# Kernel optimization log

Measured on AMD Instinct MI355X. Metric: run time of the kernel, lower is better.

## Reference

```python
"""Hybrid decoder trunk: DEPTH post-norm (DeepNorm) layers, each with
  (1) a parallel-head-group token mixer: one combined input projection whose columns are
      partitioned between a causal Conformer convolution group and a chunked gated linear
      attention (GLA) group; group outputs are concatenated and passed through one output
      projection,
  (2) 4-head cross-attention into 256 fixed memory tokens,
  (3) a dense SwiGLU FFN.
Each sub-layer: x <- LayerNorm(alpha * x + f(x)), alpha = (2*DEPTH)^(1/4).
Inputs: x (BATCH, SEQ, D_MODEL), mem (BATCH, 256, D_MODEL), per-layer weights stacked on a
leading DEPTH axis. Output: (BATCH, SEQ, D_MODEL).
"""
import math
import jax, jax.numpy as jnp
from jax import lax
import numpy as np

D_MODEL = 1024
BATCH = 4
SEQ = 8192
DEPTH = 4

D_MIX = D_MODEL
CONV_DIM = D_MIX // 2
CONV_WIDTH = 31
GLA_HEADS = 4
GLA_VAL_DIM = D_MIX // 2
GLA_HEAD_V = GLA_VAL_DIM // GLA_HEADS
GLA_KEY_DIM = GLA_VAL_DIM // 2
GLA_HEAD_K = GLA_KEY_DIM // GLA_HEADS
GATE_RANK = 16
GATE_TAU = 16.0
GLA_CHUNK = 64
IN_COLS = 2 * CONV_DIM + 2 * GLA_KEY_DIM + 2 * GLA_VAL_DIM + GATE_RANK
MEM_LEN = 256
X_HEADS = 4
X_HEAD_DIM = D_MODEL // X_HEADS
D_FF = int(math.ceil(8 * D_MODEL / 3 / 256) * 256)
DEEPNORM_ALPHA = (2 * DEPTH) ** 0.25
DEEPNORM_BETA = (8 * DEPTH) ** -0.25
LN_EPS = 1e-5


def layer_norm(x, g, b):
    xf = x.astype(jnp.float32)
    mu = jnp.mean(xf, axis=-1, keepdims=True)
    xc = xf - mu
    var = jnp.mean(xc * xc, axis=-1, keepdims=True)
    return (xc * lax.rsqrt(var + LN_EPS) * g.astype(jnp.float32) + b.astype(jnp.float32)).astype(x.dtype)


def rms_norm(x, g):
    xf = x.astype(jnp.float32)
    ms = jnp.mean(xf * xf, axis=-1, keepdims=True)
    return (xf * lax.rsqrt(ms + LN_EPS) * g.astype(jnp.float32)).astype(x.dtype)


def causal_depthwise_conv(u, w, b):
    c = u.shape[-1]
    y = lax.conv_general_dilated(
        u, w[:, None, :].astype(u.dtype), window_strides=(1,),
        padding=[(w.shape[0] - 1, 0)],
        dimension_numbers=("NWC", "WIO", "NWC"),
        feature_group_count=c)
    return y + b


def gla_chunked(q, k, v, log_a):
    """Causal gated linear attention, chunkwise form.
    q, k, log_a: (B, T, H, dk); v: (B, T, H, dv). Recurrence per head:
      S_t = diag(a_t) S_{t-1} + k_t^T v_t,  o_t = q_t S_t."""
    out_dtype = v.dtype
    bsz, t, h, dk = q.shape
    dv = v.shape[-1]
    n = t // GLA_CHUNK

    def to_chunks(z):
        return z.astype(jnp.float32).reshape(bsz, n, GLA_CHUNK, h, z.shape[-1]).transpose(0, 3, 1, 2, 4)

    qc = to_chunks(q) * (dk ** -0.5)
    kc, vc, gc = to_chunks(k), to_chunks(v), to_chunks(log_a)
    bcum = jnp.cumsum(gc, axis=3)
    b_last = bcum[:, :, :, -1:, :]
    qe = qc * jnp.exp(bcum)
    ke = kc * jnp.exp(-bcum)
    kd = kc * jnp.exp(b_last - bcum)
    causal = jnp.tril(jnp.ones((GLA_CHUNK, GLA_CHUNK), dtype=bool))
    att = jnp.einsum("bhncd,bhnsd->bhncs", qe, ke)
    att = jnp.where(causal, att, 0.0)
    o_intra = jnp.einsum("bhncs,bhnse->bhnce", att, vc)
    upd = jnp.einsum("bhncd,bhnce->bhnde", kd, vc)
    decay = jnp.exp(b_last[:, :, :, 0, :])

    def step(state, inp):
        dec, u = inp
        return dec[..., None] * state + u, state

    s0 = jnp.zeros((bsz, h, dk, dv), jnp.float32)
    _, s_prev = lax.scan(step, s0, (jnp.moveaxis(decay, 2, 0), jnp.moveaxis(upd, 2, 0)))
    s_prev = jnp.moveaxis(s_prev, 0, 2)
    o_inter = jnp.einsum("bhncd,bhnde->bhnce", qe, s_prev)
    o = (o_intra + o_inter).transpose(0, 2, 3, 1, 4).reshape(bsz, t, h, dv)
    return o.astype(out_dtype)


def hybrid_mixer(h, w_in, w_a2, b_a, conv_w, conv_b, conv_ln_g, conv_ln_b, gla_norm_g, w_out):
    bsz, t, _ = h.shape
    proj = h @ w_in
    cuts = np.cumsum([CONV_DIM, CONV_DIM, GLA_KEY_DIM, GLA_KEY_DIM, GLA_VAL_DIM, GLA_VAL_DIM]).tolist()
    c_a, c_g, q, k, v, r, a_low = jnp.split(proj, cuts, axis=-1)
    u = c_a * jax.nn.sigmoid(c_g)
    u = causal_depthwise_conv(u, conv_w, conv_b)
    u = jax.nn.silu(layer_norm(u, conv_ln_g, conv_ln_b))
    z = a_low @ w_a2 + b_a
    log_a = jax.nn.log_sigmoid(z.astype(jnp.float32)) / GATE_TAU
    heads = lambda y, d: y.reshape(bsz, t, GLA_HEADS, d)
    o = gla_chunked(heads(q, GLA_HEAD_K), heads(k, GLA_HEAD_K), heads(v, GLA_HEAD_V),
                    heads(log_a, GLA_HEAD_K))
    o = rms_norm(o, gla_norm_g) * jax.nn.silu(heads(r, GLA_HEAD_V))
    o = o.reshape(bsz, t, GLA_VAL_DIM)
    return jnp.concatenate([u, o], axis=-1) @ w_out


def memory_cross_attention(x, mem, w_q, w_kv, w_o):
    bsz, t, _ = x.shape
    q = (x @ w_q).reshape(bsz, t, X_HEADS, X_HEAD_DIM)
    kv = mem @ w_kv
    k, v = jnp.split(kv, 2, axis=-1)
    k = k.reshape(bsz, MEM_LEN, X_HEADS, X_HEAD_DIM)
    v = v.reshape(bsz, MEM_LEN, X_HEADS, X_HEAD_DIM)
    s = jnp.einsum("bthd,bmhd->bhtm", q.astype(jnp.float32), k.astype(jnp.float32)) * (X_HEAD_DIM ** -0.5)
    p = jax.nn.softmax(s, axis=-1).astype(v.dtype)
    o = jnp.einsum("bhtm,bmhd->bthd", p, v).reshape(bsz, t, D_MODEL)
    return o @ w_o


def swiglu(x, w_in, w_out):
    g, u = jnp.split(x @ w_in, 2, axis=-1)
    return (jax.nn.silu(g) * u) @ w_out


def setup_inputs(seed: int = 0) -> dict:
    key = jax.random.key(seed)
    ks = jax.random.split(key, 24)
    nrm = lambda k, shape, scale: jax.random.normal(k, shape, jnp.float32) * scale
    gain = lambda k, shape: 1.0 + nrm(k, shape, 0.02)
    L = DEPTH
    return {
        "x": nrm(ks[0], (BATCH, SEQ, D_MODEL), 1.0),
        "mem": nrm(ks[1], (BATCH, MEM_LEN, D_MODEL), 1.0),
        "ln0_g": gain(ks[2], (D_MODEL,)),
        "ln0_b": nrm(ks[3], (D_MODEL,), 0.02),
        "w_in": nrm(ks[4], (L, D_MODEL, IN_COLS), D_MODEL ** -0.5),
        "w_a2": nrm(ks[5], (L, GATE_RANK, GLA_KEY_DIM), GATE_RANK ** -0.5),
        "b_a": nrm(ks[6], (L, GLA_KEY_DIM), 0.01),
        "conv_w": nrm(ks[7], (L, CONV_WIDTH, CONV_DIM), CONV_WIDTH ** -0.5),
        "conv_b": nrm(ks[8], (L, CONV_DIM), 0.02),
        "conv_ln_g": gain(ks[9], (L, CONV_DIM)),
        "conv_ln_b": nrm(ks[10], (L, CONV_DIM), 0.02),
        "gla_norm_g": gain(ks[11], (L, GLA_HEAD_V)),
        "w_mix_out": nrm(ks[12], (L, D_MIX, D_MODEL), DEEPNORM_BETA * D_MIX ** -0.5),
        "ln1_g": gain(ks[13], (L, D_MODEL)),
        "ln1_b": nrm(ks[14], (L, D_MODEL), 0.02),
        "w_xq": nrm(ks[15], (L, D_MODEL, D_MODEL), D_MODEL ** -0.5),
        "w_xkv": jnp.concatenate([
            nrm(ks[16], (L, D_MODEL, D_MODEL), D_MODEL ** -0.5),
            nrm(jax.random.fold_in(ks[16], 1), (L, D_MODEL, D_MODEL), DEEPNORM_BETA * D_MODEL ** -0.5)], axis=-1),
        "w_xo": nrm(ks[17], (L, D_MODEL, D_MODEL), DEEPNORM_BETA * D_MODEL ** -0.5),
        "ln2_g": gain(ks[18], (L, D_MODEL)),
        "ln2_b": nrm(ks[19], (L, D_MODEL), 0.02),
        "w_ffn_in": nrm(ks[20], (L, D_MODEL, 2 * D_FF), D_MODEL ** -0.5),
        "w_ffn_out": nrm(ks[21], (L, D_FF, D_MODEL), DEEPNORM_BETA * D_FF ** -0.5),
        "ln3_g": gain(ks[22], (L, D_MODEL)),
        "ln3_b": nrm(ks[23], (L, D_MODEL), 0.02),
    }


def reference(x, mem, ln0_g, ln0_b, w_in, w_a2, b_a, conv_w, conv_b, conv_ln_g, conv_ln_b,
              gla_norm_g, w_mix_out, ln1_g, ln1_b, w_xq, w_xkv, w_xo, ln2_g, ln2_b,
              w_ffn_in, w_ffn_out, ln3_g, ln3_b):
    h = layer_norm(x, ln0_g, ln0_b)
    for l in range(DEPTH):
        mix = hybrid_mixer(h, w_in[l], w_a2[l], b_a[l], conv_w[l], conv_b[l], conv_ln_g[l],
                           conv_ln_b[l], gla_norm_g[l], w_mix_out[l])
        h = layer_norm(DEEPNORM_ALPHA * h + mix, ln1_g[l], ln1_b[l])
        xa = memory_cross_attention(h, mem, w_xq[l], w_xkv[l], w_xo[l])
        h = layer_norm(DEEPNORM_ALPHA * h + xa, ln2_g[l], ln2_b[l])
        ff = swiglu(h, w_ffn_in[l], w_ffn_out[l])
        h = layer_norm(DEEPNORM_ALPHA * h + ff, ln3_g[l], ln3_b[l])
    return h
```

## Files before the change

### kernel.hip

```cpp
#include <hip/hip_runtime.h>
#include <hip/hip_cooperative_groups.h>
#include <cstdio>
#include <cstdint>

typedef unsigned short bf16_t;
typedef unsigned u32x4 __attribute__((ext_vector_type(4)));
typedef float f32x4 __attribute__((ext_vector_type(4)));

constexpr int D = 1024, BATCH = 4, SEQ = 8192, DEPTH = 4, M = BATCH * SEQ;
constexpr int IN_COLS = 2576, PROJ_LD = 2560, MEM_LEN = 256, D_FF = 2816;
constexpr int C_CA = 0, C_CG = 512, C_Q = 1024, C_K = 1280, C_V = 1536, C_R = 2048, C_AL = 2560;
constexpr float LN_EPS = 1e-5f;
constexpr float ALPHA = 1.681792830507429f;

constexpr size_t MiB = 1u << 20;
constexpr size_t WS_CTL = 0;
constexpr size_t WS_K = 8 * MiB;
constexpr size_t WS_VT = 16 * MiB;
constexpr size_t WS_MEMB = 24 * MiB;
constexpr size_t WS_MEMP = 26 * MiB;
constexpr size_t WS_ALOW = 28 * MiB;
constexpr size_t WS_DEC = 29 * MiB;
constexpr size_t WS_CNT = 0;
constexpr size_t WS_CSP = 1 * MiB;
constexpr size_t WS_CS = 6 * MiB;
constexpr size_t WS_SLOTS = 30 * MiB;
constexpr size_t WS_MUR = 31 * MiB;
constexpr size_t WS_WT = 32 * MiB;
constexpr size_t WS_HB = 160 * MiB;
constexpr size_t WS_PROJ = 224 * MiB;
constexpr size_t WS_Q = 224 * MiB;
constexpr size_t WS_ACT = 224 * MiB;
constexpr size_t WS_UPD = 384 * MiB;
constexpr size_t WS_MIXIN = 448 * MiB;
constexpr size_t WS_END = 512 * MiB;

__host__ __device__ __forceinline__ int key_of_slot(int p) { const int e = p & 7, kg = (p >> 3) & 3; return (p & ~31) + 16 * (e >> 2) + 4 * kg + (e & 3); }
__host__ __device__ __forceinline__ int slot_of_key(int k) { const int w = k & 31; return (k & ~31) + 8 * ((w >> 2) & 3) + 4 * (w >> 4) + (w & 3); }

__device__ __forceinline__ float bf2f(bf16_t b) { return __uint_as_float(((unsigned)b) << 16); }
__device__ __forceinline__ bf16_t f2bf(float f) { unsigned u = __float_as_uint(f); return (bf16_t)((u + 0x7fffu + ((u >> 16) & 1u)) >> 16); }
__device__ __forceinline__ float ldf(const float* p) { return *p; }
__device__ __forceinline__ float ldf(const bf16_t* p) { return bf2f(*p); }
__device__ __forceinline__ float sigmoidf_(float x) { return 1.f / (1.f + __expf(-x)); }
__device__ __forceinline__ float siluf_(float x) { return x / (1.f + __expf(-x)); }
__device__ __forceinline__ float wave_sum(float v) {
#pragma unroll
    for (int o = 1; o < 64; o <<= 1) v += __shfl_xor(v, o);
    return v;
}
__device__ __forceinline__ float wave_max(float v) {
#pragma unroll
    for (int o = 1; o < 64; o <<= 1) v = fmaxf(v, __shfl_xor(v, o));
    return v;
}

namespace pg8 {
#define PG8_LAS __attribute__((address_space(3)))
typedef unsigned short bf16_t;
typedef short bf16x8 __attribute__((ext_vector_type(8)));
typedef float f32x4 __attribute__((ext_vector_type(4)));
typedef unsigned u32x4 __attribute__((ext_vector_type(4)));
constexpr int BM = 256, BK = 64, HALF = 128, HTB = HALF * BK * 2  , STAGE_BYTES = 8 * HTB, NXCD = 8, WGM = 8;

__host__ __device__ __forceinline__ int lds_byte(int r, int c) { const int st = (r >> 4) * 2 + (c >> 5), rr = r & 15, cc = c & 31, ob = rr * 64 + cc * 2; return st * 1024 + (ob ^ (((ob >> 9) & 1) << 5)); }
__host__ __device__ __forceinline__ void stage_rc(int b, int& R, int& C) { const int st = b / 1024, sb = b % 1024, swz = sb ^ (((sb >> 9) & 1) << 5); R = (st >> 1) * 16 + swz / 64; C = (st & 1) * 32 + (swz % 64) / 2; }
__host__ __device__ __forceinline__ int perm32(int rho) { const int n = rho >> 4, i = rho & 15; return 8 * (i >> 2) + 4 * n + (i & 3); }

struct Unit { int pm, pn; };
struct Gemm { const bf16_t* A; const bf16_t* Bt; int M, N, K; };

struct StaticOrder {
    int nM, nN, nwg, G, c;
    __host__ __device__ void init(int M, int N, int G_, int c_) { nM = M / BM; nN = N / BM; nwg = nM * nN; G = G_; c = c_; }
    __host__ __device__ bool next(int i, Unit& u) const {
        const long L = (long)i * G + c; if (L >= nwg) return false;
// ... 368 lines not shown
    const float mean = wave_sum(s) * (1.f / D); float s2 = 0.f;
#pragma unroll
    for (int j = 0; j < 4; ++j) { v[j] = v[j] - mean; s2 += (v[j].x * v[j].x + v[j].y * v[j].y) + (v[j].z * v[j].z + v[j].w * v[j].w); }
    const float rstd = rsqrtf(wave_sum(s2) * (1.f / D) + LN_EPS);
#pragma unroll
    for (int j = 0; j < 4; ++j) {
        const int c = (64 * j + lane) * 4;
        const f32x4 o = v[j] * rstd * *(const f32x4*)(g + c) + *(const f32x4*)(b + c);
        *((f32x4*)outf + 64 * j + lane) = o;
        *(unsigned long long*)(outb + c) = (unsigned long long)pk2(o.x, o.y) | ((unsigned long long)pk2(o.z, o.w) << 32);
    }
}


__device__ __forceinline__ void cvt_item_ln(const float* W, int K, int N, int k0, int n0, bf16_t* dst, LAS float* scr, int lane, const float* g, const float* b, float* csp, float* cbp) {
    float cs = 0.f, cb = 0.f;
#pragma unroll 8
    for (int i = 0; i < 32; ++i) { const int kk = 2 * i + (lane >> 5), n = n0 + (lane & 31); const float w = n < N ? W[(size_t)(k0 + kk) * N + n] : 0.f; const float wg = w * g[k0 + kk];
        scr[kk * 33 + (lane & 31)] = wg; cs += bf2f(f2bf(wg)); cb += b[k0 + kk] * w; }
    cs += __shfl_xor(cs, 32); cb += __shfl_xor(cb, 32);
    if (lane < 32) { csp[lane] = cs; cbp[lane] = cb; }
    LDS_WAIT(); asm volatile("" ::: "memory");
    const int c = lane & 7;
#pragma unroll
    for (int j = 0; j < 4; ++j) { const int n = (lane >> 3) + 8 * j; const LAS float* s = scr + (8 * c) * 33 + n;
        u32x4 o; o.x = pk2(s[0 * 33], s[1 * 33]); o.y = pk2(s[2 * 33], s[3 * 33]); o.z = pk2(s[4 * 33], s[5 * 33]); o.w = pk2(s[6 * 33], s[7 * 33]);
        *(u32x4*)(dst + (size_t)n * K + k0 + 8 * c) = o; }
    LDS_WAIT(); asm volatile("" ::: "memory");
}
__device__ __forceinline__ void x_row(const float* in, bf16_t* outb, float* mur, int lane) {
    const f32x4* xr = (const f32x4*)in + lane;
    f32x4 v[4]; float s = 0.f;
#pragma unroll
    for (int j = 0; j < 4; ++j) { v[j] = xr[64 * j]; s += (v[j].x + v[j].y) + (v[j].z + v[j].w);
        *(unsigned long long*)(outb + (64 * j + lane) * 4) = (unsigned long long)pk2(v[j].x, v[j].y) | ((unsigned long long)pk2(v[j].z, v[j].w) << 32); }
    const float mean = wave_sum(s) * (1.f / D); float s2 = 0.f;
#pragma unroll
    for (int j = 0; j < 4; ++j) { const f32x4 d = v[j] - mean; s2 += (d.x * d.x + d.y * d.y) + (d.z * d.z + d.w * d.w); }
    const float rstd = rsqrtf(wave_sum(s2) * (1.f / D) + LN_EPS);
    if (lane == 0) { mur[0] = mean; mur[1] = rstd; }
}
__device__ __forceinline__ void ln_row_f32(float* io, const float* g, const float* b, int lane) {
    f32x4* xr = (f32x4*)io + lane;
    f32x4 v[4]; float s = 0.f;
#pragma unroll
    for (int j = 0; j < 4; ++j) { v[j] = xr[64 * j]; s += (v[j].x + v[j].y) + (v[j].z + v[j].w); }
    const float mean = wave_sum(s) * (1.f / D); float s2 = 0.f;
#pragma unroll
    for (int j = 0; j < 4; ++j) { v[j] = v[j] - mean; s2 += (v[j].x * v[j].x + v[j].y * v[j].y) + (v[j].z * v[j].z + v[j].w * v[j].w); }
    const float rstd = rsqrtf(wave_sum(s2) * (1.f / D) + LN_EPS);
#pragma unroll
    for (int j = 0; j < 4; ++j) { const int c = (64 * j + lane) * 4; xr[64 * j] = v[j] * rstd * *(const f32x4*)(g + c) + *(const f32x4*)(b + c); }
}
typedef short bf16x8_t __attribute__((ext_vector_type(8)));
typedef unsigned u32x2_t __attribute__((ext_vector_type(2)));
__device__ __forceinline__ unsigned cvtpk(float lo, float hi) { unsigned r; asm volatile("v_cvt_pk_bf16_f32 %0, %1, %2" : "=v"(r) : "v"(lo), "v"(hi)); return r; }
__device__ __forceinline__ void att_stage(LAS unsigned char* lds, const bf16_t* src, int pitch, int tid) {
    const int r0 = tid >> 5, ch = tid & 31;
    const bf16_t* g0 = src + (size_t)r0 * pitch + ch * 8;
    LAS unsigned char* l0 = lds + r0 * 512 + ((ch ^ r0) << 4);
    u32x4 v[16];
#pragma unroll
    for (int x = 0; x < 16; ++x) v[x] = *(const u32x4*)(g0 + (size_t)(16 * x) * pitch);
#pragma unroll
    for (int x = 0; x < 16; ++x) *(LAS u32x4*)(l0 + x * 8192) = v[x];
}
__device__ __forceinline__ void att_phase(LAS unsigned char* lds, const bf16_t* Kl, const bf16_t* Vl, const bf16_t* Qb, bf16_t* Ob, int G, int tid) {
    for (int u = blockIdx.x; u < (M / 128) * 4; u += G) {
        asm volatile("" : "+v"(tid));
        const int lane = tid & 63, wave = __builtin_amdgcn_readfirstlane(tid >> 6), j = lane & 15, kg = lane >> 4;
        const int h = u & 3, pm = u >> 2, b = pm >> 6;
        att_stage(lds, Kl + (size_t)(b * 256) * 4096 + h * 256, 4096, tid);
        const bf16_t* qrow = Qb + (size_t)(pm * 128 + 16 * wave + j) * 1024 + h * 256;
        bf16_t* orow = Ob + (size_t)(pm * 128 + 16 * wave + j) * 1024 + h * 256;
        bf16x8_t qf[8];
#pragma unroll
        for (int s = 0; s < 8; ++s) qf[s] = *(const bf16x8_t*)(qrow + 32 * s + 8 * kg);
        __syncthreads();
        f32x4 acc[16];
#pragma unroll
        for (int kb = 0; kb < 16; ++kb) acc[kb] = (f32x4){0.f, 0.f, 0.f, 0.f};
        const LAS unsigned char* fbase = lds + j * 512;
#pragma unroll
        for (int s = 0; s < 8; ++s)
#pragma unroll
            for (int kb = 0; kb < 16; ++kb) { const bf16x8_t af = *(const LAS bf16x8_t*)(fbase + kb * 8192 + (((4 * s + kg) ^ j) << 4));
                acc[kb] = __builtin_amdgcn_mfma_f32_16x16x32_bf16(af, qf[s], acc[kb], 0, 0, 0); }
        float mx = acc[0][0];
#pragma unroll
        for (int kb = 0; kb < 16; ++kb) mx = fmaxf(fmaxf(mx, fmaxf(acc[kb][0], acc[kb][1])), fmaxf(acc[kb][2], acc[kb][3]));
        mx = fmaxf(mx, __shfl_xor(mx, 16)); mx = fmaxf(mx, __shfl_xor(mx, 32));
        const float cs = 0.0625f * 1.4426950408889634f, mxc = mx * cs; float sum = 0.f;
        bf16x8_t pf[8];
#pragma unroll
        for (int t = 0; t < 8; ++t) { f32x4 p0, p1;
#pragma unroll
            for (int e = 0; e < 4; ++e) { p0[e] = __builtin_amdgcn_exp2f(acc[2 * t][e] * cs - mxc); p1[e] = __builtin_amdgcn_exp2f(acc[2 * t + 1][e] * cs - mxc); }
            sum += (p0[0] + p0[1]) + (p0[2] + p0[3]) + (p1[0] + p1[1]) + (p1[2] + p1[3]);
            u32x4 w; w.x = cvtpk(p0[0], p0[1]); w.y = cvtpk(p0[2], p0[3]); w.z = cvtpk(p1[0], p1[1]); w.w = cvtpk(p1[2], p1[3]); pf[t] = __builtin_bit_cast(bf16x8_t, w); }
        sum += __shfl_xor(sum, 16); sum += __shfl_xor(sum, 32);
        const float inv = 1.f / sum;
        __syncthreads();
        att_stage(lds, Vl + (size_t)(h * 256) * 1024 + b * 256, 1024, tid);
        __syncthreads();
#pragma unroll
        for (int db = 0; db < 16; ++db) {
// ... 63 lines not shown
constexpr int GP = 72;
__device__ __forceinline__ int slot32(int c) { const int w = c & 15; return (c & ~15) + 8 * ((w >> 2) & 1) + (w & 3) + 4 * (w >> 3); }
__device__ __forceinline__ void gla_bcum(const bf16_t* ALOW, const float* wa2, const float* ba, int row0, int h, int lane, int wave, float (&bc)[8], float (&bl)[8]) {
    const u32x4 a0 = *(const u32x4*)(ALOW + (size_t)(row0 + lane) * 16), a1 = *(const u32x4*)(ALOW + (size_t)(row0 + lane) * 16 + 8);
    float al[16];
#pragma unroll
    for (int x = 0; x < 4; ++x) { al[2 * x] = __uint_as_float(a0[x] << 16); al[2 * x + 1] = __uint_as_float(a0[x] & 0xffff0000u); al[8 + 2 * x] = __uint_as_float(a1[x] << 16); al[8 + 2 * x + 1] = __uint_as_float(a1[x] & 0xffff0000u); }
#pragma unroll
    for (int x = 0; x < 8; ++x) { const int col = h * 64 + 8 * wave + x; float z = ba[col];
#pragma unroll
        for (int i = 0; i < 16; ++i) z += al[i] * wa2[i * 256 + col];
        float la = (fminf(z, 0.f) - log1pf(__expf(-fabsf(z)))) * (1.f / 16.f);
#pragma unroll
        for (int off = 1; off < 64; off <<= 1) { const float t = __shfl_up(la, off); if (lane >= off) la += t; }
        bc[x] = la; bl[x] = __shfl(la, 63); }
}
__device__ __forceinline__ void unpack8(const u32x4 v, float (&f)[8]) {
#pragma unroll
    for (int x = 0; x < 4; ++x) { f[2 * x] = __uint_as_float(v[x] << 16); f[2 * x + 1] = __uint_as_float(v[x] & 0xffff0000u); }
}
__device__ __forceinline__ void gla_g1_phase(LAS unsigned char* lds, const bf16_t* PROJ, const bf16_t* ALOW, const float* wa2, const float* ba, float* UPD, float* DEC, int G, int tid) {
    LAS bf16_t* KD = (LAS bf16_t*)lds; LAS bf16_t* VT = (LAS bf16_t*)(lds + 18432);
    for (int u = blockIdx.x; u < 2048; u += G) {
        asm volatile("" : "+v"(tid));
        const int lane = tid & 63, wave = __builtin_amdgcn_readfirstlane(tid >> 6);
        const int bh = u >> 7, n = u & 127, b = bh >> 2, h = bh & 3, row0 = b * SEQ + n * 64;
        float bc[8], bl[8];
        gla_bcum(ALOW, wa2, ba, row0, h, lane, wave, bc, bl);
        const bf16_t* pr = PROJ + (size_t)(row0 + lane) * PROJ_LD;
        float kf[8]; unpack8(*(const u32x4*)(pr + C_K + h * 64 + 8 * wave), kf);
#pragma unroll
        for (int x = 0; x < 8; ++x) KD[(8 * wave + x) * GP + lane] = f2bf(kf[x] * __expf(bl[x] - bc[x]));
        if (lane == 63) {
#pragma unroll
            for (int x = 0; x < 8; ++x) DEC[u * 64 + 8 * wave + x] = __expf(bl[x]); }
#pragma unroll
        for (int pc = 0; pc < 2; ++pc) { const int e0 = 64 * pc + 8 * wave; const u32x4 v = *(const u32x4*)(pr + C_V + h * 128 + e0);
#pragma unroll
            for (int x = 0; x < 4; ++x) { VT[(e0 + 2 * x) * GP + lane] = (bf16_t)(v[x] & 0xffffu); VT[(e0 + 2 * x + 1) * GP + lane] = (bf16_t)(v[x] >> 16); } }
        __syncthreads();
        const int eb = wave >> 1, dbk = wave & 1, i = lane & 31, kg = lane >> 5;
        f32x16_t acc;
#pragma unroll
        for (int r = 0; r < 16; ++r) acc[r] = 0.f;
#pragma unroll
        for (int s = 0; s < 4; ++s) { const bf16x8_t af = *(const LAS bf16x8_t*)(VT + (32 * eb + i) * GP + 16 * s + 8 * kg), bfr = *(const LAS bf16x8_t*)(KD + (32 * dbk + i) * GP + 16 * s + 8 * kg);
            acc = __builtin_amdgcn_mfma_f32_32x32x16_bf16(af, bfr, acc, 0, 0, 0); }
        float* up = UPD + ((size_t)u * 128 + 32 * eb + 4 * kg) * 64 + 32 * dbk + i;
#pragma unroll
        for (int r = 0; r < 16; ++r) up[((r & 3) + 8 * (r >> 2)) * 64] = acc[r];
        __syncthreads();
    }
}
__device__ __forceinline__ void gla_g2_phase(float* UPD, const float* DEC, int G, int tid) {
    for (int g = blockIdx.x * 512 + tid; g < 16 * 8192; g += G * 512) {
        const int bh = g >> 13, ed = g & 8191, d = g & 63;
        float* p = UPD + (size_t)bh * 128 * 8192 + ed; const float* dc = DEC + bh * 128 * 64 + d;
        float S = 0.f;
        for (int n0 = 0; n0 < 128; n0 += 16) { float uu[16], dd[16];
#pragma unroll
            for (int x = 0; x < 16; ++x) { uu[x] = p[(size_t)(n0 + x) * 8192]; dd[x] = dc[(n0 + x) * 64]; }
#pragma unroll
            for (int x = 0; x < 16; ++x) { p[(size_t)(n0 + x) * 8192] = S; S = dd[x] * S + uu[x]; } }
    }
}
__device__ __forceinline__ void gla_g3_phase(LAS unsigned char* lds, const bf16_t* PROJ, const bf16_t* ALOW, const float* wa2, const float* ba, const float* gn, const float* UPD, bf16_t* MIXIN, int G, int tid) {
    LAS bf16_t* KE = (LAS bf16_t*)lds; LAS bf16_t* QE = (LAS bf16_t*)(lds + 9216); LAS bf16_t* VT = (LAS bf16_t*)(lds + 18432); LAS float* RED = (LAS float*)(lds + 36864);
    for (int u = blockIdx.x; u < 2048; u += G) {
        asm volatile("" : "+v"(tid));
        const int lane = tid & 63, wave = __builtin_amdgcn_readfirstlane(tid >> 6);
        const int bh = u >> 7, n = u & 127, b = bh >> 2, h = bh & 3, row0 = b * SEQ + n * 64;
        { float bc[8], bl[8];
          gla_bcum(ALOW, wa2, ba, row0, h, lane, wave, bc, bl);
          const bf16_t* pr = PROJ + (size_t)(row0 + lane) * PROJ_LD;
          float qf[8], kf[8]; unpack8(*(const u32x4*)(pr + C_Q + h * 64 + 8 * wave), qf); unpack8(*(const u32x4*)(pr + C_K + h * 64 + 8 * wave), kf);
          f32x4 q0, q1, k0, k1;
#pragma unroll
          for (int x = 0; x < 4; ++x) { q0[x] = qf[x] * 0.125f * __expf(bc[x]); q1[x] = qf[4 + x] * 0.125f * __expf(bc[4 + x]); k0[x] = kf[x] * __expf(-bc[x]); k1[x] = kf[4 + x] * __expf(-bc[4 + x]); }
          *(LAS u32x4*)(QE + lane * GP + 8 * wave) = pg8::pack8(q0, q1); *(LAS u32x4*)(KE + lane * GP + 8 * wave) = pg8::pack8(k0, k1);
          const int pcol = slot32(lane);
#pragma unroll
          for (int pc = 0; pc < 2; ++pc) { const int e0 = 64 * pc + 8 * wave; const u32x4 v = *(const u32x4*)(pr + C_V + h * 128 + e0);
#pragma unroll
              for (int x = 0; x < 4; ++x) { VT[(e0 + 2 * x) * GP + pcol] = (bf16_t)(v[x] & 0xffffu); VT[(e0 + 2 * x + 1) * GP + pcol] = (bf16_t)(v[x] >> 16); } } }
        __syncthreads();
        const int eb = wave >> 1, cb = wave & 1, i = lane & 31, kg = lane >> 5;
        bf16x8_t qb[4];
#pragma unroll
        for (int s = 0; s < 4; ++s) qb[s] = *(const LAS bf16x8_t*)(QE + (32 * cb + i) * GP + 16 * s + 8 * kg);
        f32x16_t o;
#pragma unroll
        for (int r = 0; r < 16; ++r) o[r] = 0.f;
#pragma unroll
        for (int sb = 0; sb < 2; ++sb) if (sb <= cb) {
            f32x16_t at;
#pragma unroll
            for (int r = 0; r < 16; ++r) at[r] = 0.f;
#pragma unroll
            for (int s = 0; s < 4; ++s) { const bf16x8_t af = *(const LAS bf16x8_t*)(KE + (32 * sb + i) * GP + 16 * s + 8 * kg); at = __builtin_amdgcn_mfma_f32_32x32x16_bf16(af, qb[s], at, 0, 0, 0); }
            if (sb == cb) {
#pragma unroll
                for (int r = 0; r < 16; ++r) if ((r & 3) + 8 * (r >> 2) + 4 * kg > i) at[r] = 0.f; }
#pragma unroll
            for (int sp = 0; sp < 2; ++sp) { u32x4 w; w.x = cvtpk(at[8 * sp + 0], at[8 * sp + 1]); w.y = cvtpk(at[8 * sp + 2], at[8 * sp + 3]); w.z = cvtpk(at[8 * sp + 4], at[8 * sp + 5]); w.w = cvtpk(at[8 * sp + 6], at[8 * sp + 7]);
                const bf16x8_t af = *(const LAS bf16x8_t*)(VT + (32 * eb + i) * GP + 32 * sb + 16 * sp + 8 * kg);
                o = __builtin_amdgcn_mfma_f32_32x32x16_bf16(af, __builtin_bit_cast(bf16x8_t, w), o, 0, 0, 0); }
        }
        { const float* sp = UPD + ((size_t)u * 128 + 32 * eb + i) * 64 + 8 * kg;
#pragma unroll
          for (int s = 0; s < 4; ++s) { const f32x4 x0 = *(const f32x4*)(sp + 16 * s), x1 = *(const f32x4*)(sp + 16 * s + 4);
              o = __builtin_amdgcn_mfma_f32_32x32x16_bf16(__builtin_bit_cast(bf16x8_t, pg8::pack8(x0, x1)), qb[s], o, 0, 0, 0); } }
        float ss = 0.f;
#pragma unroll
        for (int r = 0; r < 16; ++r) ss += o[r] * o[r];
        ss += __shfl_xor(ss, 32);
        if (kg == 0) RED[eb * 64 + 32 * cb + i] = ss;
        __syncthreads();
        const float tot = (RED[32 * cb + i] + RED[64 + 32 * cb + i]) + (RED[128 + 32 * cb + i] + RED[192 + 32 * cb + i]);
        const float rstd = rsqrtf(tot * (1.f / 128.f) + LN_EPS);
        const size_t row = (size_t)(row0 + 32 * cb + i);
#pragma unroll
        for (int rg = 0; rg < 4; ++rg) { const int e = 32 * eb + 8 * rg + 4 * kg;
            const f32x4 g4 = *(const f32x4*)(gn + e); const u32x2_t rr = *(const u32x2_t*)(PROJ + row * PROJ_LD + C_R + h * 128 + e);
            const float r0 = __uint_as_float(rr.x << 16), r1 = __uint_as_float(rr.x & 0xffff0000u), r2 = __uint_as_float(rr.y << 16), r3 = __uint_as_float(rr.y & 0xffff0000u);
            u32x2_t w; w.x = cvtpk(o[4 * rg] * rstd * g4[0] * pg8::silu_fast(r0), o[4 * rg + 1] * rstd * g4[1] * pg8::silu_fast(r1));
            w.y = cvtpk(o[4 * rg + 2] * rstd * g4[2] * pg8::silu_fast(r2), o[4 * rg + 3] * rstd * g4[3] * pg8::silu_fast(r3));
            *(u32x2_t*)(MIXIN + row * D + 512 + h * 128 + e) = w; }
        __syncthreads();
    }
}

#ifndef PROBE_MASK
#define PROBE_MASK 0
#endif
#ifndef ONE_LAUNCH
#define ONE_LAUNCH 1
#endif
constexpr int NPL = 10, NPH = 2 + NPL * DEPTH + 1;
enum { PK_IN = 0, PK_CG1, PK_G2, PK_G3, PK_MIX, PK_Q, PK_ATT, PK_XO, PK_FF1, PK_FF2 };
constexpr int CSN = 9472, CS_IN = 0, CS_Q = 2816, CS_FF1 = 3840;

__global__ void __launch_bounds__(NWAVES * 64) mega(Args a) {
    extern __shared__ __attribute__((aligned(16))) unsigned char lds_raw[];
    LAS unsigned char* lds = (LAS unsigned char*)lds_raw;
    const int wave = __builtin_amdgcn_readfirstlane(threadIdx.x >> 6);
    const int G = gridDim.x, gw = blockIdx.x * NWAVES + wave, NGW = G * NWAVES;
    unsigned char* ws = a.ws;
#define INP(k) ({ int k_ = (k); asm volatile("" : "+s"(k_)); a.in[k_]; })
    float* Y = a.out;
    bf16_t* WT = (bf16_t*)(ws + WS_WT); bf16_t* YB = (bf16_t*)(ws + WS_HB); bf16_t* PROJ = (bf16_t*)(ws + WS_PROJ); bf16_t* ALOW = (bf16_t*)(ws + WS_ALOW);
    bf16_t* MIXIN = (bf16_t*)(ws + WS_MIXIN); bf16_t* Qb = (bf16_t*)(ws + WS_Q); bf16_t* ACT = (bf16_t*)(ws + WS_ACT);
    bf16_t* Kb = (bf16_t*)(ws + WS_K); bf16_t* Vt = (bf16_t*)(ws + WS_VT); bf16_t* MEMB = (bf16_t*)(ws + WS_MEMB); bf16_t* MEMP = (bf16_t*)(ws + WS_MEMP);
    float* UPD = (float*)(ws + WS_UPD); float* DEC = (float*)(ws + WS_DEC);
    float* CSP = (float*)(ws + WS_CSP); float* CS = (float*)(ws + WS_CS); float* MUR = (float*)(ws + WS_MUR);
    unsigned long long* SLOTS = (unsigned long long*)(ws + WS_SLOTS); unsigned* CNT = (unsigned*)(ws + WS_CNT);

    for (int p = a.ph_lo; p < a.ph_hi; ++p) {
      const int pkind = (p < 2 || p == NPH - 1) ? -1 : (p - 2) % NPL;
      int nrep = 1;
      if ((a.sub & 4) && (pkind == PK_IN || pkind == PK_Q || pkind == PK_FF1)) nrep = 2;
      if ((a.sub & 8) && (pkind == PK_CG1 || pkind == PK_G3)) nrep = 2;
      if ((a.sub & 16) && pkind == PK_ATT) nrep = 2;
      for (int rep = 0; rep < nrep; ++rep) {
        const bool dummy = rep + 1 < nrep;
        int tid; asm volatile("v_mbcnt_lo_u32_b32 %0, -1, 0\n\tv_mbcnt_hi_u32_b32 %0, -1, %0\n\tv_lshl_or_b32 %0, %1, 6, %0" : "=&v"(tid) : "s"(wave));
        const int lane = tid & 63;
        if (p == 0) {
            LAS float* scr = (LAS float*)(lds + wave * 16384);
            if (blockIdx.x == 0) { CNT[tid] = 0u; CNT[512 + tid] = 0u; CNT[1024 + tid] = 0u; }
            for (int it = gw; it < DEPTH * I_LAYER; it += NGW) {
                const int l = it / I_LAYER; int r = it % I_LAYER;
                bf16_t* WL = WT + WT_L0 + (size_t)l * WT_LSTRIDE;
                float* cspl = CSP + (size_t)l * 2 * 16 * CSN;
                if (r < I_IN) { const int kb = r / 81, nb = r % 81; const float* gg = l == 0 ? INP(2) : INP(22) + (l - 1) * D; const float* bb = l == 0 ? INP(3) : INP(23) + (l - 1) * D;
                    cvt_item_ln(INP(4) + (size_t)l * 1024 * IN_COLS, 1024, IN_COLS, 64 * kb, 32 * nb, WL + WO_IN + (size_t)(32 * nb) * 1024, scr, lane, gg, bb, cspl + kb * CSN + CS_IN + 32 * nb, cspl + (16 + kb) * CSN + CS_IN + 32 * nb); continue; } r -= I_IN;
                if (r < I_SQ) { const int kb = r / 32, nb = r % 32; cvt_item(INP(12) + (size_t)l * 1024 * 1024, 1024, 1024, 64 * kb, 32 * nb, WL + WO_MIX + (size_t)(32 * nb) * 1024, scr, lane); continue; } r -= I_SQ;
                if (r < I_SQ) { const int kb = r / 32, nb = r % 32;
                    cvt_item_ln(INP(15) + (size_t)l * 1024 * 1024, 1024, 1024, 64 * kb, 32 * nb, WL + WO_XQ + (size_t)(32 * nb) * 1024, scr, lane, INP(13) + l * D, INP(14) + l * D, cspl + kb * CSN + CS_Q + 32 * nb, cspl + (16 + kb) * CSN + CS_Q + 32 * nb); continue; } r -= I_SQ;
                if (r < I_SQ) { const int kb = r / 32, nb = r % 32; cvt_item(INP(17) + (size_t)l * 1024 * 1024, 1024, 1024, 64 * kb, 32 * nb, WL + WO_XO + (size_t)(32 * nb) * 1024, scr, lane); continue; } r -= I_SQ;
                if (r < I_XKV) { const int kb = r / 64, n0 = 32 * (r % 64);
                    bf16_t* dst = n0 < 1024 ? WT + WT_XK + (size_t)(l * 1024 + n0) * 1024 : WT + WT_XV + (size_t)(l * 1024 + n0 - 1024) * 1024;
                    cvt_item(INP(16) + (size_t)l * 1024 * 2048, 1024, 2048, 64 * kb, n0, dst, scr, lane); continue; } r -= I_XKV;
                if (r < I_FF1) { const int kb = r / 176, n0 = 32 * (r % 176);
                    const int drow = n0 < D_FF ? 256 * (n0 / 128) + n0 % 128 : 256 * ((n0 - D_FF) / 128) + 128 + (n0 - D_FF) % 128;
                    cvt_item_ln(INP(20) + (size_t)l * 1024 * 2 * D_FF, 1024, 2 * D_FF, 64 * kb, n0, WL + WO_FF1 + (size_t)drow * 1024, scr, lane, INP(18) + l * D, INP(19) + l * D, cspl + kb * CSN + CS_FF1 + drow, cspl + (16 + kb) * CSN + CS_FF1 + drow); continue; } r -= I_FF1;
                { const int kb = r / 32, nb = r % 32; cvt_item(INP(21) + (size_t)l * D_FF * 1024, D_FF, 1024, 64 * kb, 32 * nb, WL + WO_FF2 + (size_t)(32 * nb) * D_FF, scr, lane); }
            }
            for (int i = blockIdx.x * 512 + tid; i < 1024 * 1024; i += G * 512) {
                const int row = i >> 10, c = i & 1023, b = row >> 8, key = row & 255; const bf16_t v = f2bf(INP(1)[i]);
                MEMB[i] = v; MEMP[(size_t)(b * 256 + slot_of_key(key)) * 1024 + c] = v; }
            for (int m = gw; m < M; m += NGW) x_row(INP(0) + (size_t)m * D, YB + (size_t)m * D, MUR + 2 * (size_t)m, lane);
        } else if (p == 1) {
            for (int i = blockIdx.x * 512 + tid; i < DEPTH * 2 * CSN; i += G * 512) { const int lc = i / CSN, c = i % CSN; const float* pp = CSP + (size_t)lc * 16 * CSN + c; float s = 0.f;
#pragma unroll
                for (int kb = 0; kb < 16; ++kb) s += pp[kb * CSN];
                CS[i] = s; }
            const int half = G / 2;
            if ((int)blockIdx.x < half) { pg8::Gemm g{MEMB, WT + WT_XK, 1024, 4096, 1024}; pg8::StaticOrderT<1024, 4096> S; S.init(half, (int)blockIdx.x);
                pg8::EpiBf16 E{Kb, 4096}; pg8::gemm_phase<pg8::EpiBf16, pg8::StaticOrderT<1024, 4096>, true, true, 1024>(lds, g, S, E, tid); }
            else { pg8::Gemm g{WT + WT_XV, MEMP, 4096, 1024, 1024}; pg8::StaticOrderT<4096, 1024> S; S.init(G - half, (int)blockIdx.x - half);
                pg8::EpiBf16 E{Vt, 1024}; pg8::gemm_phase<pg8::EpiBf16, pg8::StaticOrderT<4096, 1024>, true, true, 1024>(lds, g, S, E, tid); }
        } else if (p == NPH - 1) {
            const float* gg = INP(22) + (DEPTH - 1) * D; const float* bb = INP(23) + (DEPTH - 1) * D;
            for (int m = gw; m < M; m += NGW) ln_row_f32(Y + (size_t)m * D, gg, bb, lane);
        } else {
            const int l = (p - 2) / NPL, kind = (p - 2) % NPL;
            const bf16_t* WL = WT + WT_L0 + (size_t)l * WT_LSTRIDE;
            const float* csl = CS + (size_t)l * 2 * CSN; const float* cbl = csl + CSN;
            if (kind == PK_IN) { pg8::Gemm g{YB, WL + WO_IN, M, 2816, 1024}; pg8::StaticOrderT<M, 2816> S; S.init(G, (int)blockIdx.x);
                pg8::EpiProjLN E{PROJ, ALOW, MUR, csl + CS_IN, cbl + CS_IN}; pg8::gemm_phase<pg8::EpiProjLN, pg8::StaticOrderT<M, 2816>, true, true, 1024>(lds, g, S, E, tid); }
            else if (kind == PK_CG1) {
                if (a.sub & 1) conv_phase(lds, PROJ, INP(7) + l * 31 * 512, INP(8) + l * 512, INP(9) + l * 512, INP(10) + l * 512, MIXIN, G, tid);
                if (a.sub & 2) gla_g1_phase(lds, PROJ, ALOW, INP(5) + l * 16 * 256, INP(6) + l * 256, UPD, DEC, G, tid); }
            else if (kind == PK_G2) { gla_g2_phase(UPD, DEC, G, tid); }
            else if (kind == PK_G3) { gla_g3_phase(lds, PROJ, ALOW, INP(5) + l * 16 * 256, INP(6) + l * 256, INP(11) + l * 128, UPD, MIXIN, G, tid); }
            else if (kind == PK_MIX || kind == PK_XO) {
                const bool mix = kind == PK_MIX;
                pg8::Gemm g{mix ? MIXIN : Qb, WL + (mix ? WO_MIX : WO_XO), M, 1024, 1024}; pg8::StaticOrderT<M, 1024> S; S.init(G, (int)blockIdx.x);
                const float* gp = mix ? (l == 0 ? INP(2) : INP(22) + (l - 1) * D) : INP(13) + l * D; const float* bp = mix ? (l == 0 ? INP(3) : INP(23) + (l - 1) * D) : INP(14) + l * D;
                pg8::EpiResLN E{(mix && l == 0) ? INP(0) : nullptr, nullptr, YB, MUR, gp, bp, SLOTS, CNT + (3 * l + (mix ? 0 : 1)) * 128, ALPHA, lds};
                pg8::gemm_phase<pg8::EpiResLN, pg8::StaticOrderT<M, 1024>, true, true, 1024>(lds, g, S, E, tid); }
            else if (kind == PK_Q) { pg8::Gemm g{YB, WL + WO_XQ, M, 1024, 1024}; pg8::StaticOrderT<M, 1024> S; S.init(G, (int)blockIdx.x);
                pg8::EpiBf16LN E{Qb, 1024, MUR, csl + CS_Q, cbl + CS_Q}; pg8::gemm_phase<pg8::EpiBf16LN, pg8::StaticOrderT<M, 1024>, true, true, 1024>(lds, g, S, E, tid); }
            else if (kind == PK_ATT) { att_phase(lds, Kb + l * 1024, Vt + (size_t)l * 1024 * 1024, Qb, dummy ? MIXIN : Qb, G, tid); }
            else if (kind == PK_FF1) { pg8::Gemm g{YB, WL + WO_FF1, M, 2 * D_FF, 1024}; pg8::StaticOrderT<M, 2 * D_FF> S; S.init(G, (int)blockIdx.x);
                pg8::EpiSwigluLN E{ACT, MUR, csl + CS_FF1, cbl + CS_FF1}; pg8::gemm_phase<pg8::EpiSwigluLN, pg8::StaticOrderT<M, 2 * D_FF>, true, true, 1024>(lds, g, S, E, tid); }
            else { pg8::Gemm g{ACT, WL + WO_FF2, M, 1024, D_FF}; pg8::StaticOrderT<M, 1024> S; S.init(G, (int)blockIdx.x);
                pg8::EpiResLN E{nullptr, l == DEPTH - 1 ? Y : nullptr, YB, MUR, INP(18) + l * D, INP(19) + l * D, SLOTS, CNT + (3 * l + 2) * 128, ALPHA, lds};
                pg8::gemm_phase<pg8::EpiResLN, pg8::StaticOrderT<M, 1024>, true, true, D_FF>(lds, g, S, E, tid); }
        }
      }
        if (p + 1 < a.ph_hi) cg::this_grid().sync();
    }
}

#undef INP
extern "C" void kernel_launch(void* const* d_in, const int* in_sizes, int n_in, void* d_out, int out_size, void* d_ws, size_t ws_size, hipStream_t stream) {
    if (n_in != 24 || out_size != M * D || ws_size < WS_END) { fprintf(stderr, "kernel_launch: unexpected shapes (n_in %d out %d ws %zu)\n", n_in, out_size, ws_size); return; }
    static int grid = 0;
    if (grid == 0) {
        int dev = 0, cus = 0, per_cu = 0;
        (void)hipGetDevice(&dev); (void)hipDeviceGetAttribute(&cus, hipDeviceAttributeMultiprocessorCount, dev);
        if (hipFuncSetAttribute((const void*)mega, hipFuncAttributeMaxDynamicSharedMemorySize, LDS_BYTES) != hipSuccess) { fprintf(stderr, "kernel_launch: hipFuncSetAttribute failed\n"); grid = -1; return; }
        if (hipOccupancyMaxActiveBlocksPerMultiprocessor(&per_cu, (const void*)mega, NWAVES * 64, LDS_BYTES) != hipSuccess || per_cu < 1) { fprintf(stderr, "kernel_launch: occupancy query says %d\n", per_cu); per_cu = 1; }
        (void)hipGetLastError();
        grid = cus;
    }
    if (grid < 0) return;
    Args a{};
    for (int i = 0; i < 24; ++i) a.in[i] = (const float*)d_in[i];
    a.out = (float*)d_out; a.ws = (unsigned char*)d_ws;
#if ONE_LAUNCH
    a.ph_lo = 0; a.ph_hi = NPH; a.sub = 3 | PROBE_MASK;
    void* kargs[] = {&a};
    hipError_t e = hipLaunchCooperativeKernel((const void*)mega, dim3(grid), dim3(NWAVES * 64), kargs, LDS_BYTES, stream);
    if (e != hipSuccess) fprintf(stderr, "kernel_launch: cooperative launch failed: %s\n", hipGetErrorString(e));
#else
    for (int p = 0; p < NPH; ++p) { a.ph_lo = p; a.ph_hi = p + 1; a.sub = 3; hipLaunchKernelGGL(mega, dim3(grid), dim3(NWAVES * 64), LDS_BYTES, stream, a); }
#endif
}
```

Measured before the change: 6.504 ms.

## Replace cooperative grid sync with hierarchical per-XCD atomic barrier

Adds a two-level barrier that counts blocks per XCD and only elects one block per XCD to synchronise across XCDs. It replaces cg::this_grid().sync() between phases after the first. The aim is to cut the cost of the many grid-wide syncs in the persistent megakernel. It also adds probe sub-flags that repeat phases or barriers, and makes the G2 scan write to a separate output so dummy repeats leave the data intact. The hand-written fences and spin timeouts carry correctness risk.

```diff
diff --git a/kernel.hip b/kernel.hip
--- a/kernel.hip
+++ b/kernel.hip
@@ -22,6 +22,7 @@
 constexpr size_t WS_ALOW = 28 * MiB;
 constexpr size_t WS_DEC = 29 * MiB;
 constexpr size_t WS_CNT = 0;
+constexpr size_t WS_BAR = 65536;
 constexpr size_t WS_CSP = 1 * MiB;
 constexpr size_t WS_CS = 6 * MiB;
 constexpr size_t WS_SLOTS = 30 * MiB;
@@ -496,6 +497,102 @@
 #pragma unroll
     for (int j = 0; j < 4; ++j) { const int c = (64 * j + lane) * 4; xr[64 * j] = v[j] * rstd * *(const f32x4*)(g + c) + *(const f32x4*)(b + c); }
 }
+#define XB_TMO      128
+#define XB_XCNT(j)  (256  + 64 * (j))
+#define XB_XSUB(j)  (1280 + 64 * (j))
+#define XB_XGEN(j)  (2304 + 64 * (j))
+#define XB_TOP      3328
+#define XB_TOPGEN   3392
+#define XCD_BAR_WORDS 3456
+#define XB_SPIN_CAP (1u << 18)
+
+__device__ __forceinline__ unsigned xb_ld(unsigned* p)              { return __hip_atomic_load(p, __ATOMIC_RELAXED, __HIP_MEMORY_SCOPE_AGENT); }
+__device__ __forceinline__ unsigned xb_add(unsigned* p, unsigned v) { return __hip_atomic_fetch_add(p, v, __ATOMIC_RELAXED, __HIP_MEMORY_SCOPE_AGENT); }
+__device__ __forceinline__ unsigned xb_xcc_id() { return (unsigned)__builtin_amdgcn_s_getreg((3 << 11) | 20) & 0xFu; }
+#define XB_SPIN(cond, bar) do { unsigned _sp = 0; while (cond) { __builtin_amdgcn_s_sleep(1); \
+    if ((++_sp & 255u) == 0u) { if (xb_ld(&(bar)[XB_TMO])) break; if (_sp > XB_SPIN_CAP) { atomicAdd(&(bar)[XB_TMO], 1u); break; } } } } while (0)
+
+struct XcdBarrier {
+    unsigned* bar; unsigned x;
+    volatile LAS unsigned* st;
+};
+
+__device__ __forceinline__ XcdBarrier xcd_barrier_post(unsigned* bar, volatile LAS unsigned* st) {
+    XcdBarrier b; b.bar = bar; b.x = xb_xcc_id(); b.st = st;
+    if (threadIdx.x == 0) (void)xb_add(&bar[XB_XCNT(b.x)], 1u);
+    return b;
+}
+__device__ __forceinline__ void xcd_barrier_complete(unsigned* bar, unsigned x, unsigned& nloc, unsigned& nx) {
+    const unsigned G = gridDim.x * gridDim.y * gridDim.z;
+    unsigned sum, cnt, mine, sp = 0u;
+    for (;;) {
+        sum = 0u; cnt = 0u; mine = 0u;
+#pragma unroll
+        for (unsigned j = 0; j < 16; ++j) { const unsigned c = xb_ld(&bar[XB_XCNT(j)]); sum += c; cnt += (c > 0u) ? 1u : 0u; mine = (j == x) ? c : mine; }
+        if (sum == G) break;
+        __builtin_amdgcn_s_sleep(1);
+        if ((++sp & 255u) == 0u) { if (xb_ld(&bar[XB_TMO])) break; if (sp > XB_SPIN_CAP) { atomicAdd(&bar[XB_TMO], 1u); break; } }
+    }
+    nloc = mine > 0u ? mine : 1u; nx = cnt > 0u ? cnt : 1u;
+}
+
+__device__ __forceinline__ void xcd_barrier(const XcdBarrier& b) {
+    asm volatile("s_waitcnt vmcnt(0)" ::: "memory");
+    __syncthreads();
+    if (threadIdx.x == 0) {
+        unsigned* bar = b.bar;
+        __builtin_amdgcn_s_waitcnt(0);
+        unsigned nloc = b.st[0], nx = b.st[1];
+        if (nloc == 0u) { xcd_barrier_complete(bar, b.x, nloc, nx); b.st[0] = nloc; b.st[1] = nx; }
+        const unsigned old = xb_add(&bar[XB_XSUB(b.x)], 1u);
+        const unsigned gen = old / nloc;
+        if (old + 1u == (gen + 1u) * nloc) {
+            __builtin_amdgcn_fence(__ATOMIC_RELEASE, "agent");
+            asm volatile("s_waitcnt vmcnt(0)" ::: "memory");
+            const unsigned og = xb_add(&bar[XB_TOP], 1u);
+            const unsigned tg = og / nx;
+            if (og + 1u == (tg + 1u) * nx) xb_add(&bar[XB_TOPGEN], 1u);
+            else XB_SPIN(xb_ld(&bar[XB_TOPGEN]) == tg, bar);
+            __builtin_amdgcn_fence(__ATOMIC_ACQUIRE, "agent");
+            xb_add(&bar[XB_XGEN(b.x)], 1u);
+            asm volatile("s_waitcnt vmcnt(0)" ::: "memory");
+        } else {
+            XB_SPIN(xb_ld(&bar[XB_XGEN(b.x)]) == gen, bar);
+            __builtin_amdgcn_fence(__ATOMIC_ACQUIRE, "agent");
+            asm volatile("s_waitcnt vmcnt(0)" ::: "memory");
+        }
+    }
+    __syncthreads();
+}
+
+template <bool REL, bool ACQ> __device__ __forceinline__ void xcd_barrier_v(const XcdBarrier& b) {
+    asm volatile("s_waitcnt vmcnt(0)" ::: "memory");
+    __syncthreads();
+    if (threadIdx.x == 0) {
+        unsigned* bar = b.bar;
+        __builtin_amdgcn_s_waitcnt(0);
+        unsigned nloc = b.st[0], nx = b.st[1];
+        if (nloc == 0u) { xcd_barrier_complete(bar, b.x, nloc, nx); b.st[0] = nloc; b.st[1] = nx; }
+        const unsigned old = xb_add(&bar[XB_XSUB(b.x)], 1u);
+        const unsigned gen = old / nloc;
+        if (old + 1u == (gen + 1u) * nloc) {
+            if (REL) __builtin_amdgcn_fence(__ATOMIC_RELEASE, "agent");
+            asm volatile("s_waitcnt vmcnt(0)" ::: "memory");
+            const unsigned og = xb_add(&bar[XB_TOP], 1u);
+            const unsigned tg = og / nx;
+            if (og + 1u == (tg + 1u) * nx) xb_add(&bar[XB_TOPGEN], 1u);
+            else XB_SPIN(xb_ld(&bar[XB_TOPGEN]) == tg, bar);
+            if (ACQ) __builtin_amdgcn_fence(__ATOMIC_ACQUIRE, "agent");
+            xb_add(&bar[XB_XGEN(b.x)], 1u);
+            asm volatile("s_waitcnt vmcnt(0)" ::: "memory");
+        } else {
+            XB_SPIN(xb_ld(&bar[XB_XGEN(b.x)]) == gen, bar);
+            if (ACQ) __builtin_amdgcn_fence(__ATOMIC_ACQUIRE, "agent");
+            asm volatile("s_waitcnt vmcnt(0)" ::: "memory");
+        }
+    }
+    __syncthreads();
+}
 typedef short bf16x8_t __attribute__((ext_vector_type(8)));
 typedef unsigned u32x2_t __attribute__((ext_vector_type(2)));
 __device__ __forceinline__ unsigned cvtpk(float lo, float hi) { unsigned r; asm volatile("v_cvt_pk_bf16_f32 %0, %1, %2" : "=v"(r) : "v"(lo), "v"(hi)); return r; }
@@ -665,16 +762,16 @@
         __syncthreads();
     }
 }
-__device__ __forceinline__ void gla_g2_phase(float* UPD, const float* DEC, int G, int tid) {
+__device__ __forceinline__ void gla_g2_phase(float* UPD, float* SP, const float* DEC, int G, int tid) {
     for (int g = blockIdx.x * 512 + tid; g < 16 * 8192; g += G * 512) {
         const int bh = g >> 13, ed = g & 8191, d = g & 63;
-        float* p = UPD + (size_t)bh * 128 * 8192 + ed; const float* dc = DEC + bh * 128 * 64 + d;
+        const float* p = UPD + (size_t)bh * 128 * 8192 + ed; float* po = SP + (size_t)bh * 128 * 8192 + ed; const float* dc = DEC + bh * 128 * 64 + d;
         float S = 0.f;
         for (int n0 = 0; n0 < 128; n0 += 16) { float uu[16], dd[16];
 #pragma unroll
             for (int x = 0; x < 16; ++x) { uu[x] = p[(size_t)(n0 + x) * 8192]; dd[x] = dc[(n0 + x) * 64]; }
 #pragma unroll
-            for (int x = 0; x < 16; ++x) { p[(size_t)(n0 + x) * 8192] = S; S = dd[x] * S + uu[x]; } }
+            for (int x = 0; x < 16; ++x) { po[(size_t)(n0 + x) * 8192] = S; S = dd[x] * S + uu[x]; } }
     }
 }
 __device__ __forceinline__ void gla_g3_phase(LAS unsigned char* lds, const bf16_t* PROJ, const bf16_t* ALOW, const float* wa2, const float* ba, const float* gn, const float* UPD, bf16_t* MIXIN, int G, int tid) {
@@ -768,12 +865,19 @@
     float* CSP = (float*)(ws + WS_CSP); float* CS = (float*)(ws + WS_CS); float* MUR = (float*)(ws + WS_MUR);
     unsigned long long* SLOTS = (unsigned long long*)(ws + WS_SLOTS); unsigned* CNT = (unsigned*)(ws + WS_CNT);
 
+    volatile LAS unsigned* bst = (volatile LAS unsigned*)(lds + 143360);
+    if (threadIdx.x == 0) { bst[0] = 0u; bst[1] = 0u; }
+    __syncthreads();
+    XcdBarrier xbar; xbar.bar = (unsigned*)(ws + WS_BAR); xbar.x = 0; xbar.st = bst;
+    if (a.ph_hi - a.ph_lo > 1) xbar = xcd_barrier_post((unsigned*)(ws + WS_BAR), bst);
     for (int p = a.ph_lo; p < a.ph_hi; ++p) {
       const int pkind = (p < 2 || p == NPH - 1) ? -1 : (p - 2) % NPL;
       int nrep = 1;
       if ((a.sub & 4) && (pkind == PK_IN || pkind == PK_Q || pkind == PK_FF1)) nrep = 2;
       if ((a.sub & 8) && (pkind == PK_CG1 || pkind == PK_G3)) nrep = 2;
       if ((a.sub & 16) && pkind == PK_ATT) nrep = 2;
+      if ((a.sub & 64) && p < 2) nrep = 2;
+      if ((a.sub & 128) && pkind == PK_G2) nrep = 2;
       for (int rep = 0; rep < nrep; ++rep) {
         const bool dummy = rep + 1 < nrep;
         int tid; asm volatile("v_mbcnt_lo_u32_b32 %0, -1, 0\n\tv_mbcnt_hi_u32_b32 %0, -1, %0\n\tv_lshl_or_b32 %0, %1, 6, %0" : "=&v"(tid) : "s"(wave));
@@ -825,7 +929,7 @@
             else if (kind == PK_CG1) {
                 if (a.sub & 1) conv_phase(lds, PROJ, INP(7) + l * 31 * 512, INP(8) + l * 512, INP(9) + l * 512, INP(10) + l * 512, MIXIN, G, tid);
                 if (a.sub & 2) gla_g1_phase(lds, PROJ, ALOW, INP(5) + l * 16 * 256, INP(6) + l * 256, UPD, DEC, G, tid); }
-            else if (kind == PK_G2) { gla_g2_phase(UPD, DEC, G, tid); }
+            else if (kind == PK_G2) { gla_g2_phase(UPD, dummy ? (float*)a.out : UPD, DEC, G, tid); }
             else if (kind == PK_G3) { gla_g3_phase(lds, PROJ, ALOW, INP(5) + l * 16 * 256, INP(6) + l * 256, INP(11) + l * 128, UPD, MIXIN, G, tid); }
             else if (kind == PK_MIX || kind == PK_XO) {
                 const bool mix = kind == PK_MIX;
@@ -843,7 +947,7 @@
                 pg8::gemm_phase<pg8::EpiResLN, pg8::StaticOrderT<M, 1024>, true, true, D_FF>(lds, g, S, E, tid); }
         }
       }
-        if (p + 1 < a.ph_hi) cg::this_grid().sync();
+        if (p + 1 < a.ph_hi) { if (p == 0) cg::this_grid().sync(); else xcd_barrier(xbar); if (a.sub & 256) xcd_barrier(xbar); if (a.sub & 512) xcd_barrier_v<false, false>(xbar); }
     }
 }
 
@@ -864,6 +968,7 @@
     for (int i = 0; i < 24; ++i) a.in[i] = (const float*)d_in[i];
     a.out = (float*)d_out; a.ws = (unsigned char*)d_ws;
 #if ONE_LAUNCH
+    if (hipMemsetAsync((char*)d_ws + WS_BAR, 0, 16384, stream) != hipSuccess) { fprintf(stderr, "kernel_launch: memset of the barrier words failed\n"); return; }
     a.ph_lo = 0; a.ph_hi = NPH; a.sub = 3 | PROBE_MASK;
     void* kargs[] = {&a};
     hipError_t e = hipLaunchCooperativeKernel((const void*)mega, dim3(grid), dim3(NWAVES * 64), kargs, LDS_BYTES, stream);
```

Result: faster. 5.808 ms (-10.7%).
